# Kernel tuning notes

Hardware: AMD Instinct MI355X
Metric: run time of the kernel (lower is better)

The kernel has to match this reference:

```python
"""Hybrid bidirectional encoder trunk (2 layers) applied to two request groups with shared weights.

Inputs:
  x_prompt (BATCH, SEQ, D_MODEL), x_sample (DEC_BATCH, DEC_SEQ, D_MODEL)
  c_prompt (BATCH, D_MODEL), c_sample (DEC_BATCH, D_MODEL)  per-sequence conditioning
  followed by the learned parameters (shared by both groups).
Outputs: (y_prompt (BATCH, SEQ, D_MODEL), y_sample (DEC_BATCH, DEC_SEQ, D_MODEL)).

Layer pattern: even layers = [differential attention | GQA with qk-RMSNorm + 2-D axial rotary]
as parallel head groups behind one combined input projection and one output projection;
odd layers = 2-D neighbourhood attention with learned relative position bias.
Every token mixer and every channel mixer (gated MLP with centred depthwise conv) is a
pre-RMSNorm sub-layer modulated by adaLN shift/scale/gate from c. Final RMSNorm.
"""
import math
import jax, jax.numpy as jnp
from jax import lax

D_MODEL = 1024
BATCH = 2
SEQ = 16384
DEPTH = 2
DEC_BATCH = 8
DEC_SEQ = 2048

GRID_W = 64
HEAD_DIM = 64
N_EVEN = (DEPTH + 1) // 2
N_ODD = DEPTH // 2
DIFF_HEADS = 4
DIFF_VDIM = 2 * HEAD_DIM
GQA_HEADS = 8
GQA_KV_HEADS = 2
GQA_GROUP = GQA_HEADS // GQA_KV_HEADS
NA_HEADS = D_MODEL // HEAD_DIM
NA_KH_MAX = 8
NA_KW = 16
NA_BLOCK = GRID_W
DIFF_QK_W = DIFF_HEADS * 2 * HEAD_DIM
DIFF_V_W = DIFF_HEADS * DIFF_VDIM
GQA_Q_W = GQA_HEADS * HEAD_DIM
GQA_KV_W = GQA_KV_HEADS * HEAD_DIM
EVEN_SPLITS = [DIFF_QK_W, 2 * DIFF_QK_W, 2 * DIFF_QK_W + DIFF_V_W,
               2 * DIFF_QK_W + DIFF_V_W + GQA_Q_W,
               2 * DIFF_QK_W + DIFF_V_W + GQA_Q_W + GQA_KV_W]
EVEN_IN_W = 2 * DIFF_QK_W + DIFF_V_W + GQA_Q_W + 2 * GQA_KV_W
MIX_W = DIFF_V_W + GQA_Q_W
NA_W = NA_HEADS * HEAD_DIM
D_FF = 2816
CONV_W = 3
Q_BLOCK = 128
ROPE_THETA = 10000.0
EPS = 1e-6
SUBLN_EPS = 1e-5


def rmsnorm(x, g, eps=EPS):
    xf = x.astype(jnp.float32)
    y = xf * lax.rsqrt(jnp.mean(xf * xf, axis=-1, keepdims=True) + eps)
    return (y * g.astype(jnp.float32)).astype(x.dtype)


def rope_1d(seq, dim):
    inv = ROPE_THETA ** (-jnp.arange(0, dim, 2, dtype=jnp.float32) / dim)
    t = jnp.arange(seq, dtype=jnp.float32)
    return t[:, None] * inv[None, :]


def rope_axial(seq, dim):
    half = dim // 2
    inv = ROPE_THETA ** (-jnp.arange(0, half, 2, dtype=jnp.float32) / half)
    t = jnp.arange(seq, dtype=jnp.int32)
    row = (t // GRID_W).astype(jnp.float32)
    col = (t % GRID_W).astype(jnp.float32)
    return jnp.concatenate([row[:, None] * inv[None, :], col[:, None] * inv[None, :]], axis=-1)


def apply_rope(x, ang):
    shape = (ang.shape[0],) + (1,) * (x.ndim - 3) + (ang.shape[1],)
    cos = jnp.cos(ang).reshape(shape).astype(x.dtype)
    sin = jnp.sin(ang).reshape(shape).astype(x.dtype)
    x1, x2 = jnp.split(x, 2, axis=-1)
    return jnp.concatenate([x1 * cos - x2 * sin, x2 * cos + x1 * sin], axis=-1)


def even_mixer(h, w_in, w_out, lam_vec, subln_g, qk_g, layer_idx):
    """Parallel head groups: differential attention (A) | GQA with axial rotary (B)."""
    b, s, _ = h.shape
    nb = s // Q_BLOCK
    proj = h @ w_in
    qa, ka, va, qb, kb, vb = jnp.split(proj, EVEN_SPLITS, axis=-1)
    ang1 = rope_1d(s, HEAD_DIM)
    qa = apply_rope(qa.reshape(b, s, DIFF_HEADS, 2, HEAD_DIM), ang1)
    ka = apply_rope(ka.reshape(b, s, DIFF_HEADS, 2, HEAD_DIM), ang1)
    va = va.reshape(b, s, DIFF_HEADS, DIFF_VDIM)
    lambda_init = 0.8 - 0.6 * math.exp(-0.3 * layer_idx)
    lf = lam_vec.astype(jnp.float32)
    lam = jnp.exp(jnp.sum(lf[0] * lf[1])) - jnp.exp(jnp.sum(lf[2] * lf[3])) + lambda_init
    ang2 = rope_axial(s, HEAD_DIM)
    qb = apply_rope(rmsnorm(qb.reshape(b, s, GQA_KV_HEADS, GQA_GROUP, HEAD_DIM), qk_g[0]), ang2)
    kb = apply_rope(rmsnorm(kb.reshape(b, s, GQA_KV_HEADS, HEAD_DIM), qk_g[1]), ang2)
    vb = vb.reshape(b, s, GQA_KV_HEADS, HEAD_DIM)
    scale = HEAD_DIM ** -0.5

    def block(qs):
        qa_b, qb_b = qs
        sa = jnp.einsum('bqhcd,bkhcd->bhcqk', qa_b, ka).astype(jnp.float32) * scale
        pa = jax.nn.softmax(sa, axis=-1)
        pdiff = pa[:, :, 0] - lam * pa[:, :, 1]
        oa = jnp.einsum('bhqk,bkhe->bqhe', pdiff.astype(va.dtype), va)
        oa = rmsnorm(oa, subln_g, eps=SUBLN_EPS) * (1.0 - lambda_init)
        sb = jnp.einsum('bqngd,bknd->bngqk', qb_b, kb).astype(jnp.float32) * scale
        pb = jax.nn.softmax(sb, axis=-1)
        ob = jnp.einsum('bngqk,bknd->bqngd', pb.astype(vb.dtype), vb)
        return jnp.concatenate([oa.reshape(b, Q_BLOCK, DIFF_V_W),
                                ob.reshape(b, Q_BLOCK, GQA_Q_W)], axis=-1)

    qa_blk = qa.reshape(b, nb, Q_BLOCK, DIFF_HEADS, 2, HEAD_DIM).swapaxes(0, 1)
    qb_blk = qb.reshape(b, nb, Q_BLOCK, GQA_KV_HEADS, GQA_GROUP, HEAD_DIM).swapaxes(0, 1)
    o = lax.map(block, (qa_blk, qb_blk))
    o = o.swapaxes(0, 1).reshape(b, s, MIX_W)
    return o @ w_out


def na_indices(s):
    """Per-query neighbour indices (s, kh*NA_KW) and relative-bias indices."""
    rows = s // GRID_W
    kh = min(NA_KH_MAX, rows)
    t = jnp.arange(s, dtype=jnp.int32)
    r = t // GRID_W
    col = t % GRID_W
    rs = jnp.clip(r - kh // 2, 0, rows - kh)
    cs = jnp.clip(col - NA_KW // 2, 0, GRID_W - NA_KW)
    kr = rs[:, None, None] + jnp.arange(kh, dtype=jnp.int32)[None, :, None]
    kc = cs[:, None, None] + jnp.arange(NA_KW, dtype=jnp.int32)[None, None, :]
    idx = (kr * GRID_W + kc).reshape(s, kh * NA_KW)
    dr = kr - r[:, None, None] + (NA_KH_MAX - 1)
    dc = kc - col[:, None, None] + (NA_KW - 1)
    bias_idx = (dr * (2 * NA_KW - 1) + dc).reshape(s, kh * NA_KW)
    return idx, bias_idx


def odd_mixer(h, w_qkv, rpb, w_out):
    """2-D neighbourhood attention with learned per-head relative position bias."""
    b, s, _ = h.shape
    nb = s // NA_BLOCK
    qkv = (h @ w_qkv).reshape(b, s, 3, NA_HEADS, HEAD_DIM)
    q, k, v = qkv[:, :, 0], qkv[:, :, 1], qkv[:, :, 2]
    idx, bias_idx = na_indices(s)
    n_keys = idx.shape[-1]
    rpb_flat = rpb.reshape(NA_HEADS, -1)
    scale = HEAD_DIM ** -0.5

    def block(xs):
        q_b, idx_b, bidx_b = xs
        kg = jnp.take(k, idx_b, axis=1)
        vg = jnp.take(v, idx_b, axis=1)
        bias = rpb_flat[:, bidx_b].astype(jnp.float32)
        sc = jnp.einsum('bqhd,bqkhd->bhqk', q_b, kg).astype(jnp.float32) * scale + bias[None]
        p = jax.nn.softmax(sc, axis=-1)
        o = jnp.einsum('bhqk,bqkhd->bqhd', p.astype(v.dtype), vg)
        return o.reshape(b, NA_BLOCK, NA_W)

    q_blk = q.reshape(b, nb, NA_BLOCK, NA_HEADS, HEAD_DIM).swapaxes(0, 1)
    o = lax.map(block, (q_blk, idx.reshape(nb, NA_BLOCK, n_keys),
                        bias_idx.reshape(nb, NA_BLOCK, n_keys)))
    o = o.swapaxes(0, 1).reshape(b, s, NA_W)
    return o @ w_out


def conv_ffn(h, w_up, conv_w, conv_b, w_down):
    """Gated MLP with centred depthwise conv (width 3) over positions after the up-projection."""
    u = h @ w_up
    up = jnp.pad(u, ((0, 0), (1, 1), (0, 0)))
    u = up[:, :-2] * conv_w[0] + up[:, 1:-1] * conv_w[1] + up[:, 2:] * conv_w[2] + conv_b
    gate, val = jnp.split(u, 2, axis=-1)
    return (jax.nn.silu(gate) * val) @ w_down


def trunk(x, c, ada_w, ada_b, norm_g, even_w_in, even_w_out, diff_lambda, diff_subln_g,
          gqa_qk_g, odd_w_qkv, odd_rpb, odd_w_out, ffn_w_up, ffn_conv_w, ffn_conv_b,
          ffn_w_down, final_g):
    c_act = jax.nn.silu(c)
    for l in range(DEPTH):
        mod = c_act @ ada_w[l] + ada_b[l]
        sh1, sc1, g1, sh2, sc2, g2 = [m[:, None, :] for m in jnp.split(mod, 6, axis=-1)]
        h = rmsnorm(x, norm_g[l, 0]) * (1.0 + sc1) + sh1
        if l % 2 == 0:
            e = l // 2
            m = even_mixer(h, even_w_in[e], even_w_out[e], diff_lambda[e], diff_subln_g[e],
                           gqa_qk_g[e], l)
        else:
            o = l // 2
            m = odd_mixer(h, odd_w_qkv[o], odd_rpb[o], odd_w_out[o])
        x = x + g1 * m
        h = rmsnorm(x, norm_g[l, 1]) * (1.0 + sc2) + sh2
        x = x + g2 * conv_ffn(h, ffn_w_up[l], ffn_conv_w[l], ffn_conv_b[l], ffn_w_down[l])
    return rmsnorm(x, final_g)


def setup_inputs(seed: int = 0) -> dict:
    key = jax.random.key(seed)
    ks = jax.random.split(key, 20)
    D = D_MODEL

    def nrm(k, shape, scale):
        return jax.random.normal(k, shape, jnp.float32) * scale

    return {
        "x_prompt": nrm(ks[0], (BATCH, SEQ, D), 1.0),
        "x_sample": nrm(ks[1], (DEC_BATCH, DEC_SEQ, D), 1.0),
        "c_prompt": nrm(ks[2], (BATCH, D), 1.0),
        "c_sample": nrm(ks[3], (DEC_BATCH, D), 1.0),
        "ada_w": nrm(ks[4], (DEPTH, D, 6 * D), D ** -0.5),
        "ada_b": nrm(ks[5], (DEPTH, 6 * D), 0.02),
        "norm_g": 1.0 + nrm(ks[6], (DEPTH, 2, D), 0.02),
        "even_w_in": nrm(ks[7], (N_EVEN, D, EVEN_IN_W), D ** -0.5),
        "even_w_out": nrm(ks[8], (N_EVEN, MIX_W, D), MIX_W ** -0.5),
        "diff_lambda": nrm(ks[9], (N_EVEN, 4, HEAD_DIM), 0.1),
        "diff_subln_g": 1.0 + nrm(ks[10], (N_EVEN, DIFF_VDIM), 0.02),
        "gqa_qk_g": 1.0 + nrm(ks[11], (N_EVEN, 2, HEAD_DIM), 0.02),
        "odd_w_qkv": nrm(ks[12], (N_ODD, D, 3 * NA_W), D ** -0.5),
        "odd_rpb": nrm(ks[13], (N_ODD, NA_HEADS, 2 * NA_KH_MAX - 1, 2 * NA_KW - 1), 0.5),
        "odd_w_out": nrm(ks[14], (N_ODD, NA_W, D), NA_W ** -0.5),
        "ffn_w_up": nrm(ks[15], (DEPTH, D, 2 * D_FF), D ** -0.5),
        "ffn_conv_w": nrm(ks[16], (DEPTH, CONV_W, 2 * D_FF), CONV_W ** -0.5),
        "ffn_conv_b": nrm(ks[17], (DEPTH, 2 * D_FF), 0.02),
        "ffn_w_down": nrm(ks[18], (DEPTH, D_FF, D), D_FF ** -0.5),
        "final_g": 1.0 + nrm(ks[19], (D,), 0.02),
    }


def reference(x_prompt, x_sample, c_prompt, c_sample, ada_w, ada_b, norm_g, even_w_in,
              even_w_out, diff_lambda, diff_subln_g, gqa_qk_g, odd_w_qkv, odd_rpb, odd_w_out,
              ffn_w_up, ffn_conv_w, ffn_conv_b, ffn_w_down, final_g):
    y_prompt = trunk(x_prompt, c_prompt, ada_w, ada_b, norm_g, even_w_in, even_w_out,
                     diff_lambda, diff_subln_g, gqa_qk_g, odd_w_qkv, odd_rpb, odd_w_out,
                     ffn_w_up, ffn_conv_w, ffn_conv_b, ffn_w_down, final_g)
    y_sample = trunk(x_sample, c_sample, ada_w, ada_b, norm_g, even_w_in, even_w_out,
                     diff_lambda, diff_subln_g, gqa_qk_g, odd_w_qkv, odd_rpb, odd_w_out,
                     ffn_w_up, ffn_conv_w, ffn_conv_b, ffn_w_down, final_g)
    return (y_prompt, y_sample)
```

## Files before the change

kernel.hip:

```cpp
#include <hip/hip_runtime.h>
#include <hip/hip_cooperative_groups.h>
#include <cstdio>
namespace cg = cooperative_groups;

typedef unsigned short u16;
typedef __attribute__((ext_vector_type(8))) short bf16x8;
typedef __attribute__((ext_vector_type(16))) float f32x16;
typedef __attribute__((ext_vector_type(4))) unsigned u32x4;
typedef __attribute__((ext_vector_type(2))) unsigned u32x2;
typedef __attribute__((ext_vector_type(2))) float f32x2;
typedef __attribute__((ext_vector_type(2))) __bf16 bf16v2;

#define DI __device__ __forceinline__
#define MFMA(a, b, c) __builtin_amdgcn_mfma_f32_32x32x16_bf16((a), (b), (c), 0, 0, 0)

#ifndef ONE_LAUNCH
#define ONE_LAUNCH 1
#endif

constexpr int NTHR = 512;
constexpr int DM = 1024;
constexpr int NTOK = 49152;
constexpr int NTOK_P = 32768;
constexpr int SP = 16384, SS = 2048;
// ... 538 lines not shown
          for (int ni = 0; ni < 2; ++ni)
#pragma unroll
            for (int j = 0; j < 4; ++j) {
              u32x2 v = {pk_bf16(acc[mi][ni][4 * j], acc[mi][ni][4 * j + 1]), pk_bf16(acc[mi][ni][4 * j + 2], acc[mi][ni][4 * j + 3])};
              *(u32x2*)(wbase + mi * 32 * RS + (ni * 32 + 8 * j) * 2) = v;
            }
      }
      __syncthreads();
      {
        const int q4 = tid & 31, seg = tid >> 5;
        const int ch = nt * 128 + 4 * q4;
        const float* cw = p.ffn_conv_w + (size_t)ga.layer * 3 * 5632;
        const float* cb = p.ffn_conv_b + (size_t)ga.layer * 5632;
        float4 wg[3], wv[3];
#pragma unroll
        for (int t3 = 0; t3 < 3; ++t3) { wg[t3] = *(const float4*)(cw + t3 * 5632 + ch); wv[t3] = *(const float4*)(cw + t3 * 5632 + DFF + ch); }
        const float4 bg = *(const float4*)(cb + ch);
        const float4 bv = *(const float4*)(cb + DFF + ch);
        const char* gbase = lds + q4 * 8;
        const char* vbase = lds + 256 + q4 * 8;
        const int R0 = 1 + seg * 16;
        const int Rend = (R0 + 16 < 255) ? (R0 + 16) : 255;
        auto ld4 = [&](const char* b_, int R) -> float4 {
          const u32x2 u = *(const u32x2*)(b_ + R * RS);
          float4 f = {__uint_as_float(u.x << 16), __uint_as_float(u.x & 0xffff0000u), __uint_as_float(u.y << 16), __uint_as_float(u.y & 0xffff0000u)};
          return f;
        };
        float4 pg = ld4(gbase, R0 - 1), pvv = ld4(vbase, R0 - 1);
        float4 cg_ = ld4(gbase, R0), cv_ = ld4(vbase, R0);
        u16* Aout = (u16*)(p.ws + OFF_BIG) + (ptrdiff_t)(tokbase + pos0) * DFF + ch;
#pragma unroll 4
        for (int R = R0; R < Rend; ++R) {
          const float4 ng = ld4(gbase, R + 1), nv = ld4(vbase, R + 1);
          if (pos0 + R < S) {
            const int tflat = pos0 + R;
            const int ps = (tflat < NTOK_P) ? (tflat & (SP - 1)) : ((tflat - NTOK_P) & (SS - 1));
            const int Ss = (tflat < NTOK_P) ? SP : SS;
            const float mp = (ps == 0) ? 0.f : 1.f;
            const float mn = (ps == Ss - 1) ? 0.f : 1.f;
            float g[4], v[4];
            g[0] = mp * pg.x * wg[0].x + cg_.x * wg[1].x + mn * ng.x * wg[2].x + bg.x;
            g[1] = mp * pg.y * wg[0].y + cg_.y * wg[1].y + mn * ng.y * wg[2].y + bg.y;
            g[2] = mp * pg.z * wg[0].z + cg_.z * wg[1].z + mn * ng.z * wg[2].z + bg.z;
            g[3] = mp * pg.w * wg[0].w + cg_.w * wg[1].w + mn * ng.w * wg[2].w + bg.w;
            v[0] = mp * pvv.x * wv[0].x + cv_.x * wv[1].x + mn * nv.x * wv[2].x + bv.x;
            v[1] = mp * pvv.y * wv[0].y + cv_.y * wv[1].y + mn * nv.y * wv[2].y + bv.y;
            v[2] = mp * pvv.z * wv[0].z + cv_.z * wv[1].z + mn * nv.z * wv[2].z + bv.z;
            v[3] = mp * pvv.w * wv[0].w + cv_.w * wv[1].w + mn * nv.w * wv[2].w + bv.w;
            float a_[4];
#pragma unroll
            for (int e = 0; e < 4; ++e) a_[e] = g[e] * __builtin_amdgcn_rcpf(1.f + fexp2(-1.4426950408889634f * g[e])) * v[e];
            u32x2 ov = {pk_bf16(a_[0], a_[1]), pk_bf16(a_[2], a_[3])};
            *(u32x2*)(Aout + (ptrdiff_t)R * DFF) = ov;
          }
          pg = cg_; pvv = cv_; cg_ = ng; cv_ = nv;
        }
      }
    }
  }
}

constexpr int ATT_STAGE = 24576;
template <int DV, bool NA>
DI void flash_pass(f32x16 (&o)[DV / 32], const u16* __restrict__ Qp, const u16* __restrict__ Kb, int ldk,
                   const u16* __restrict__ Vt, int S, int tile0, int ntiles, char* lds, float cscale,
                   int wlo, int whi, const float* bias_lds, int r_w, int qc) {
  const int tid = opaque_tid(), lane = tid & 63;
  const int h = lane >> 5, r = lane & 31;
  bf16x8 q[4];
#pragma unroll
  for (int ks = 0; ks < 4; ++ks) q[ks] = *(const bf16x8*)(Qp + ks * 16 + h * 8);
#pragma unroll
  for (int mv = 0; mv < DV / 32; ++mv)
#pragma unroll
    for (int i = 0; i < 16; ++i) o[mv][i] = 0.f;
  float m_run = -INFINITY, l_run = 0.f;
  const int lr = tid >> 3, lc = tid & 7;
  const int wsw = lr * 128 + ((lc ^ ((lr >> 1) & 7)) << 4);
  u32x4 rk, rv[DV / 64];
  auto gload = [&](int ti) {
    const size_t key0 = (size_t)(tile0 + ti) * 64;
    rk = *(const u32x4*)(Kb + (key0 + lr) * ldk + lc * 8);
#pragma unroll
    for (int i = 0; i < DV / 64; ++i) rv[i] = *(const u32x4*)(Vt + (size_t)(lr + 64 * i) * S + key0 + lc * 8);
  };
  auto swrite = [&](int st) {
    char* ks_ = lds + st * ATT_STAGE;
    *(u32x4*)(ks_ + wsw) = rk;
#pragma unroll
    for (int i = 0; i < DV / 64; ++i) *(u32x4*)(ks_ + 8192 + i * 8192 + wsw) = rv[i];
  };
  const int pr = (r & 0x13) | ((r & 4) << 1) | ((r & 8) >> 1);
  const int ksw = (pr >> 1) & 7;
  const int vsw = (r >> 1) & 7;
  const int cs_ = NA ? min(max(qc - 8, 0), 48) : 0;
  __syncthreads();
  gload(0);
  swrite(0);
  if (ntiles > 1) gload(1);
  __syncthreads();
  for (int ti = 0; ti < ntiles; ++ti) {
    if (ti + 1 < ntiles) {
      swrite((ti + 1) & 1);
      if (ti + 2 < ntiles) gload(ti + 2);
    }
    const char* st = lds + (ti & 1) * ATT_STAGE;
    const bool active = !NA || ((tile0 + ti) >= wlo && (tile0 + ti) <= whi);
    if (active) {
      f32x16 s0, s1;
#pragma unroll
      for (int i = 0; i < 16; ++i) { s0[i] = 0.f; s1[i] = 0.f; }
      {
        bf16x8 ka[4], kb_[4];
#pragma unroll
        for (int ks = 0; ks < 4; ++ks) {
          const int co = ((2 * ks + h) ^ ksw) << 4;
          ka[ks] = *(const bf16x8*)(st + pr * 128 + co);
          kb_[ks] = *(const bf16x8*)(st + (32 + pr) * 128 + co);
        }
        asm volatile("" ::: "memory");
#pragma unroll
        for (int ks = 0; ks < 4; ++ks) {
          s0 = MFMA(ka[ks], q[ks], s0);
          s1 = MFMA(kb_[ks], q[ks], s1);
        }
      }
      bf16x8 vf0[2][DV / 32];
#pragma unroll
      for (int c2 = 0; c2 < 2; ++c2) {
        const int co = ((2 * c2 + h) ^ vsw) << 4;
#pragma unroll
        for (int mv = 0; mv < DV / 32; ++mv) vf0[c2][mv] = *(const bf16x8*)(st + 8192 + (mv * 32 + r) * 128 + co);
      }
      asm volatile("" ::: "memory");
      float t[32];
#pragma unroll
      for (int i = 0; i < 16; ++i) { t[i] = s0[i]; t[16 + i] = s1[i]; }
      if (NA) {
        const int kr = tile0 + ti;
        const int brow = (kr - r_w + 7) * 31;
#pragma unroll
        for (int e = 0; e < 32; ++e) {
          const int i = e & 15, j = i >> 2;
          const int kc = (e >> 4) * 32 + 16 * (j >> 1) + 8 * h + 4 * (j & 1) + (i & 3);
          const bool valid = (kc >= cs_) && (kc < cs_ + 16);
          const int bi = valid ? (brow + kc - qc + 15) : 0;
          const float bv = bias_lds[bi];
          t[e] = valid ? (t[e] + bv) : -INFINITY;
        }
      }
      float mx = t[0];
#pragma unroll
      for (int e = 1; e < 32; ++e) mx = fmaxf(mx, t[e]);
      mx = fmaxf(mx, __shfl_xor(mx, 32));
      if (__builtin_amdgcn_ballot_w64(mx > m_run + 8.f) != 0ull) {
        const float m_new = fmaxf(m_run, mx);
        const float alpha = fexp2(m_run - m_new);
        l_run *= alpha;
        m_run = m_new;
#pragma unroll
        for (int mv = 0; mv < DV / 32; ++mv)
#pragma unroll
          for (int i = 0; i < 16; ++i) o[mv][i] *= alpha;
      }
      float ls = 0.f;
#pragma unroll
      for (int e = 0; e < 32; ++e) { t[e] = fexp2(t[e] - m_run); ls += t[e]; }
      l_run += ls;
      bf16x8 pf[2][2];
#pragma unroll
      for (int kb = 0; kb < 2; ++kb)
#pragma unroll
        for (int c2 = 0; c2 < 2; ++c2) {
          const int e0 = kb * 16 + c2 * 8;
          u32x4 pw = {pk_bf16(t[e0], t[e0 + 1]), pk_bf16(t[e0 + 2], t[e0 + 3]), pk_bf16(t[e0 + 4], t[e0 + 5]), pk_bf16(t[e0 + 6], t[e0 + 7])};
          pf[kb][c2] = __builtin_bit_cast(bf16x8, pw);
        }
      bf16x8 vf1[2][DV / 32];
#pragma unroll
      for (int c2 = 0; c2 < 2; ++c2) {
        const int co = ((4 + 2 * c2 + h) ^ vsw) << 4;
#pragma unroll
        for (int mv = 0; mv < DV / 32; ++mv) vf1[c2][mv] = *(const bf16x8*)(st + 8192 + (mv * 32 + r) * 128 + co);
      }
      asm volatile("" ::: "memory");
#pragma unroll
      for (int c2 = 0; c2 < 2; ++c2)
#pragma unroll
        for (int mv = 0; mv < DV / 32; ++mv) o[mv] = MFMA(vf0[c2][mv], pf[0][c2], o[mv]);
#pragma unroll
      for (int c2 = 0; c2 < 2; ++c2)
#pragma unroll
        for (int mv = 0; mv < DV / 32; ++mv) o[mv] = MFMA(vf1[c2][mv], pf[1][c2], o[mv]);
    }
    __syncthreads();
  }
  const float lt = l_run + __shfl_xor(l_run, 32);
  const float inv = 1.f / lt;
#pragma unroll
  for (int mv = 0; mv < DV / 32; ++mv)
#pragma unroll
    for (int i = 0; i < 16; ++i) o[mv][i] *= inv;
}


DI void flash_pass_q2(f32x16 (&o)[2][2], const u16* __restrict__ Qp0, const u16* __restrict__ Qp1,
                      const u16* __restrict__ Kb, int ldk, const u16* __restrict__ Vt, int S, int ntiles, char* lds) {
  const int tid = opaque_tid(), lane = tid & 63;
  const int h = lane >> 5, r = lane & 31;
  bf16x8 q[2][4];
#pragma unroll
  for (int ks = 0; ks < 4; ++ks) {
    q[0][ks] = *(const bf16x8*)(Qp0 + ks * 16 + h * 8);
    q[1][ks] = *(const bf16x8*)(Qp1 + ks * 16 + h * 8);
  }
#pragma unroll
  for (int hq = 0; hq < 2; ++hq)
#pragma unroll
    for (int mv = 0; mv < 2; ++mv)
#pragma unroll
      for (int i = 0; i < 16; ++i) o[hq][mv][i] = 0.f;
  float m_run[2] = {-INFINITY, -INFINITY}, l_run[2] = {0.f, 0.f};
  const int lr = tid >> 3, lc = tid & 7;
  const int wsw = lr * 128 + ((lc ^ ((lr >> 1) & 7)) << 4);
  u32x4 rk, rv;
  auto gload = [&](int ti) {
    const size_t key0 = (size_t)ti * 64;
    rk = *(const u32x4*)(Kb + (key0 + lr) * ldk + lc * 8);
    rv = *(const u32x4*)(Vt + (size_t)lr * S + key0 + lc * 8);
  };
  auto swrite = [&](int st) {
    char* ks_ = lds + st * ATT_STAGE;
    *(u32x4*)(ks_ + wsw) = rk;
    *(u32x4*)(ks_ + 8192 + wsw) = rv;
  };
  const int pr = (r & 0x13) | ((r & 4) << 1) | ((r & 8) >> 1);
  const int ksw = (pr >> 1) & 7;
  const int vsw = (r >> 1) & 7;
  __syncthreads();
  gload(0);
  swrite(0);
  if (ntiles > 1) gload(1);
  __syncthreads();
  for (int ti = 0; ti < ntiles; ++ti) {
    if (ti + 1 < ntiles) {
      swrite((ti + 1) & 1);
      if (ti + 2 < ntiles) gload(ti + 2);
    }
    const char* st = lds + (ti & 1) * ATT_STAGE;
    f32x16 s[2][2];
#pragma unroll
    for (int hq = 0; hq < 2; ++hq)
#pragma unroll
      for (int kb = 0; kb < 2; ++kb)
#pragma unroll
        for (int i = 0; i < 16; ++i) s[hq][kb][i] = 0.f;
    {
      bf16x8 ka[4], kb_[4];
#pragma unroll
      for (int ks = 0; ks < 4; ++ks) {
        const int co = ((2 * ks + h) ^ ksw) << 4;
        ka[ks] = *(const bf16x8*)(st + pr * 128 + co);
        kb_[ks] = *(const bf16x8*)(st + (32 + pr) * 128 + co);
      }
      asm volatile("" ::: "memory");
#pragma unroll
      for (int ks = 0; ks < 4; ++ks) {
        s[0][0] = MFMA(ka[ks], q[0][ks], s[0][0]);
        s[0][1] = MFMA(kb_[ks], q[0][ks], s[0][1]);
        s[1][0] = MFMA(ka[ks], q[1][ks], s[1][0]);
        s[1][1] = MFMA(kb_[ks], q[1][ks], s[1][1]);
      }
    }
    bf16x8 pf[2][2][2];
#pragma unroll
    for (int hq = 0; hq < 2; ++hq) {
      float t[32];
#pragma unroll
      for (int i = 0; i < 16; ++i) { t[i] = s[hq][0][i]; t[16 + i] = s[hq][1][i]; }
      float mx = t[0];
#pragma unroll
      for (int e = 1; e < 32; ++e) mx = fmaxf(mx, t[e]);
      mx = fmaxf(mx, __shfl_xor(mx, 32));
      if (__builtin_amdgcn_ballot_w64(mx > m_run[hq] + 8.f) != 0ull) {
        const float m_new = fmaxf(m_run[hq], mx);
        const float alpha = fexp2(m_run[hq] - m_new);
        l_run[hq] *= alpha;
        m_run[hq] = m_new;
#pragma unroll
        for (int mv = 0; mv < 2; ++mv)
#pragma unroll
          for (int i = 0; i < 16; ++i) o[hq][mv][i] *= alpha;
      }
      float ls = 0.f;
#pragma unroll
      for (int e = 0; e < 32; ++e) { t[e] = fexp2(t[e] - m_run[hq]); ls += t[e]; }
      l_run[hq] += ls;
#pragma unroll
      for (int kb = 0; kb < 2; ++kb)
#pragma unroll
        for (int c2 = 0; c2 < 2; ++c2) {
          const int e0 = kb * 16 + c2 * 8;
          u32x4 pw = {pk_bf16(t[e0], t[e0 + 1]), pk_bf16(t[e0 + 2], t[e0 + 3]), pk_bf16(t[e0 + 4], t[e0 + 5]), pk_bf16(t[e0 + 6], t[e0 + 7])};
          pf[hq][kb][c2] = __builtin_bit_cast(bf16x8, pw);
        }
    }
    bf16x8 vf[2][2][2];
#pragma unroll
    for (int kb = 0; kb < 2; ++kb)
#pragma unroll
      for (int c2 = 0; c2 < 2; ++c2) {
        const int co = ((4 * kb + 2 * c2 + h) ^ vsw) << 4;
#pragma unroll
        for (int mv = 0; mv < 2; ++mv) vf[kb][c2][mv] = *(const bf16x8*)(st + 8192 + (mv * 32 + r) * 128 + co);
      }
    asm volatile("" ::: "memory");
#pragma unroll
    for (int kb = 0; kb < 2; ++kb)
#pragma unroll
      for (int c2 = 0; c2 < 2; ++c2)
#pragma unroll
        for (int mv = 0; mv < 2; ++mv) {
          o[0][mv] = MFMA(vf[kb][c2][mv], pf[0][kb][c2], o[0][mv]);
          o[1][mv] = MFMA(vf[kb][c2][mv], pf[1][kb][c2], o[1][mv]);
        }
    __syncthreads();
  }
#pragma unroll
  for (int hq = 0; hq < 2; ++hq) {
    const float lt = l_run[hq] + __shfl_xor(l_run[hq], 32);
    const float inv = 1.f / lt;
#pragma unroll
    for (int mv = 0; mv < 2; ++mv)
#pragma unroll
      for (int i = 0; i < 16; ++i) o[hq][mv][i] *= inv;
  }
}

DI void flash_pass_na(f32x16 (&o)[2], const u16* __restrict__ Qp, const u16* __restrict__ Kb, int ldk,
                      const u16* __restrict__ Vt, int S, int tile0, int ntiles, char* lds, int wlo, int whi,
                      const float* bias_lds, int qrow, int rs_q, int qcol, int cs0, int hsel) {
  const int tid = opaque_tid(), lane = tid & 63;
  const int h = lane >> 5, r = lane & 31;
  bf16x8 q[4];
#pragma unroll
  for (int ks = 0; ks < 4; ++ks) q[ks] = *(const bf16x8*)(Qp + ks * 16 + h * 8);
#pragma unroll
  for (int mv = 0; mv < 2; ++mv)
#pragma unroll
    for (int i = 0; i < 16; ++i) o[mv][i] = 0.f;
  float m_run = -1e30f, l_run = 0.f;
  const int lr = tid >> 3, lc = tid & 7;
  const int wsw = lr * 128 + ((lc ^ ((lr >> 1) & 7)) << 4);
  constexpr int NA_STAGE = 32768;
  u32x4 rk[2], rv[2];
  auto gload = [&](int ti) {
    const size_t key0 = (size_t)(tile0 + ti) * 64;
#pragma unroll
    for (int hh = 0; hh < 2; ++hh) {
      rk[hh] = *(const u32x4*)(Kb + (key0 + lr) * ldk + hh * 64 + lc * 8);
      rv[hh] = *(const u32x4*)(Vt + (size_t)(hh * 64 + lr) * S + key0 + lc * 8);
    }
  };
  auto swrite = [&](int st) {
    char* ks_ = lds + st * NA_STAGE;
#pragma unroll
    for (int hh = 0; hh < 2; ++hh) {
      *(u32x4*)(ks_ + hh * 16384 + wsw) = rk[hh];
      *(u32x4*)(ks_ + hh * 16384 + 8192 + wsw) = rv[hh];
    }
  };
  const int pr = (r & 0x13) | ((r & 4) << 1) | ((r & 8) >> 1);
  const int krow = cs0 + pr;
  const int ksw = (krow >> 1) & 7;
  const int vsw = (r >> 1) & 7;
  const int vch0 = cs0 >> 3;
  const int csq = min(max(qcol - 8, 0), 48);
  bool navalid[16];
#pragma unroll
  for (int i = 0; i < 16; ++i) {
    const int j = i >> 2;
    const int kc = cs0 + 16 * (j >> 1) + 8 * h + 4 * (j & 1) + (i & 3);
    navalid[i] = (unsigned)(kc - csq) < 16u;
  }
  const int dcb = cs0 + 8 * h - qcol + 15;
  __syncthreads();
  gload(0);
  swrite(0);
  if (ntiles > 1) gload(1);
  __syncthreads();
  for (int ti = 0; ti < ntiles; ++ti) {
    if (ti + 1 < ntiles) {
      swrite((ti + 1) & 1);
      if (ti + 2 < ntiles) gload(ti + 2);
    }
    const char* st = lds + (ti & 1) * NA_STAGE + hsel * 16384;
    const int kr = tile0 + ti;
    if (kr >= wlo && kr <= whi) {
      f32x16 s0;
#pragma unroll
      for (int i = 0; i < 16; ++i) s0[i] = 0.f;
      {
        bf16x8 ka[4];
#pragma unroll
        for (int ks = 0; ks < 4; ++ks) ka[ks] = *(const bf16x8*)(st + krow * 128 + (((2 * ks + h) ^ ksw) << 4));
        asm volatile("" ::: "memory");
#pragma unroll
        for (int ks = 0; ks < 4; ++ks) s0 = MFMA(ka[ks], q[ks], s0);
      }
      bf16x8 vf[2][2];
#pragma unroll
      for (int c2 = 0; c2 < 2; ++c2) {
        const int co = ((vch0 + 2 * c2 + h) ^ vsw) << 4;
#pragma unroll
        for (int mv = 0; mv < 2; ++mv) vf[c2][mv] = *(const bf16x8*)(st + 8192 + (mv * 32 + r) * 128 + co);
      }
      asm volatile("" ::: "memory");
      const bool rowok = (kr >= rs_q) && (kr <= rs_q + 7);
      const int bidx = rowok ? ((kr - qrow + 7) * 31 + dcb) : 64;
      float t[16];
#pragma unroll
      for (int i = 0; i < 16; ++i) {
        const int j = i >> 2;
        const int kco = 16 * (j >> 1) + 4 * (j & 1) + (i & 3);
        const bool ok = navalid[i] && rowok;
        const float bv = bias_lds[ok ? (bidx + kco) : 0];
        t[i] = ok ? (s0[i] + bv) : -INFINITY;
      }
      float mx = t[0];
#pragma unroll
      for (int e = 1; e < 16; ++e) mx = fmaxf(mx, t[e]);
      mx = fmaxf(mx, __shfl_xor(mx, 32));
      if (__builtin_amdgcn_ballot_w64(mx > m_run + 8.f) != 0ull) {
        const float m_new = fmaxf(m_run, mx);
        const float alpha = fexp2(m_run - m_new);
        l_run *= alpha;
        m_run = m_new;
#pragma unroll
        for (int mv = 0; mv < 2; ++mv)
#pragma unroll
          for (int i = 0; i < 16; ++i) o[mv][i] *= alpha;
      }
      float ls = 0.f;
#pragma unroll
      for (int e = 0; e < 16; ++e) { t[e] = fexp2(t[e] - m_run); ls += t[e]; }
      l_run += ls;
#pragma unroll
      for (int c2 = 0; c2 < 2; ++c2) {
        const int e0 = c2 * 8;
        u32x4 pw = {pk_bf16(t[e0], t[e0 + 1]), pk_bf16(t[e0 + 2], t[e0 + 3]), pk_bf16(t[e0 + 4], t[e0 + 5]), pk_bf16(t[e0 + 6], t[e0 + 7])};
        const bf16x8 pf = __builtin_bit_cast(bf16x8, pw);
#pragma unroll
        for (int mv = 0; mv < 2; ++mv) o[mv] = MFMA(vf[c2][mv], pf, o[mv]);
      }
    }
    __syncthreads();
  }
  const float lt = l_run + __shfl_xor(l_run, 32);
  const float inv = 1.f / lt;
#pragma unroll
  for (int mv = 0; mv < 2; ++mv)
#pragma unroll
    for (int i = 0; i < 16; ++i) o[mv][i] *= inv;
}

DI void phase_attn0(const Params& p, char* lds) {
  const int tid = opaque_tid(), lane = tid & 63, w = tid >> 6;
  const int h = lane >> 5, r = lane & 31;
  const u16* QK = (const u16*)(p.ws + OFF_BIG);
  const u16* VT = (const u16*)(p.ws + OFF_VT0);
  u16* O = (u16*)(p.ws + OFF_H);
  float* stash = (float*)(p.ws + OFF_STASH) + (((size_t)blockIdx.x * 8 + w) * 64 + lane) * 64;
  float lam;
  {
    const float* lf = p.diff_lambda;
    float a = lf[lane] * lf[64 + lane];
    float b = lf[128 + lane] * lf[192 + lane];
#pragma unroll
    for (int o_ = 1; o_ < 64; o_ <<= 1) { a += __shfl_xor(a, o_); b += __shfl_xor(b, o_); }
    lam = __expf(a) - __expf(b) + 0.2f;
  }
  const int total = 1536;
  const int G = gridDim.x;
  const bool dyn = ((G & 7) == 0);
  unsigned* qhead = (unsigned*)(p.ws + OFF_BAR + 256 * (1 + (blockIdx.x & 7)));
  volatile int* qslot = (volatile int*)(lds + 2 * ATT_STAGE + 4096);
  for (int it0 = 0;; ++it0) {
    int lt;
    if (dyn) {
      __syncthreads();
      if (tid == 0) *qslot = (int)__hip_atomic_fetch_add(qhead, 1u, __ATOMIC_RELAXED, __HIP_MEMORY_SCOPE_AGENT);
      __syncthreads();
      const int k = *qslot;
      const int per = G >> 3;
      const int it = k / per;
      if (it * G >= total) break;
      lt = it * G + (blockIdx.x & 7) * per + (k - it * per);
    } else {
      if (it0 * G >= total) break;
      lt = it0 * G + blockIdx.x;
    }
    if (lt >= total) continue;
    int cls, bb, head, qb, S, tokbase;
    if (lt < 512) { cls = 0; bb = lt >> 8; head = (lt >> 6) & 3; qb = lt & 63; }
    else if (lt < 1024) { int u = lt - 512; cls = 1; bb = u >> 8; head = (u >> 6) & 3; qb = u & 63; }
    else if (lt < 1280) { int u = lt - 1024; cls = 0; bb = 2 + (u >> 5); head = (u >> 3) & 3; qb = u & 7; }
    else { int u = lt - 1280; cls = 1; bb = 2 + (u >> 5); head = (u >> 3) & 3; qb = u & 7; }
    if (bb < 2) { S = SP; tokbase = bb * SP; } else { S = SS; tokbase = NTOK_P + (bb - 2) * SS; }
    const int tq = tokbase + qb * 256 + w * 32 + r;
    const u16* Kseq = QK + (size_t)tokbase * QK0_LD;
    const u16* Vseq = VT + (size_t)640 * tokbase;
    if (cls == 0) {
      f32x16 o[4];
#pragma unroll 1
      for (int comp = 0; comp < 2; ++comp) {
        const int hc = head * 2 + comp;
        flash_pass<128, false>(o, QK + (size_t)tq * QK0_LD + hc * 64, Kseq + 512 + hc * 64, QK0_LD,
                               Vseq + (size_t)(head * 128) * S, S, 0, S >> 6, lds, QK_SCALE_LOG2, 0, 0, nullptr, 0, 0);
        if (comp == 0) {
#pragma unroll
          for (int mv = 0; mv < 4; ++mv) {
#pragma unroll
            for (int i = 0; i < 4; ++i) {
              float4 v4 = {o[mv][4 * i], o[mv][4 * i + 1], o[mv][4 * i + 2], o[mv][4 * i + 3]};
              *(float4*)(stash + mv * 16 + i * 4) = v4;
            }
            asm volatile("" ::: "memory");
          }
        }
      }
      float ss = 0.f;
#pragma unroll
      for (int mv = 0; mv < 4; ++mv) {
#pragma unroll
        for (int i = 0; i < 4; ++i) {
          const float4 s4 = *(const float4*)(stash + mv * 16 + i * 4);
          float v;
          v = s4.x - lam * o[mv][4 * i]; o[mv][4 * i] = v; ss += v * v;
          v = s4.y - lam * o[mv][4 * i + 1]; o[mv][4 * i + 1] = v; ss += v * v;
          v = s4.z - lam * o[mv][4 * i + 2]; o[mv][4 * i + 2] = v; ss += v * v;
          v = s4.w - lam * o[mv][4 * i + 3]; o[mv][4 * i + 3] = v; ss += v * v;
        }
        asm volatile("" ::: "memory");
      }
      ss += __shfl_xor(ss, 32);
      const float rs = rsqrtf(ss * (1.f / 128.f) + 1e-5f) * 0.8f;
      u16* orow = O + (size_t)tq * DM + head * 128;
#pragma unroll
      for (int mv = 0; mv < 4; ++mv) {
#pragma unroll
        for (int jp = 0; jp < 2; ++jp) {
          u32x2 XY[2];
#pragma unroll
          for (int jj = 0; jj < 2; ++jj) {
            const int j = 2 * jp + jj;
            const float4 g = *(const float4*)(p.diff_subln_g + mv * 32 + 8 * j + 4 * h);
            XY[jj] = (u32x2){pk_bf16(o[mv][4 * j] * rs * g.x, o[mv][4 * j + 1] * rs * g.y),
                             pk_bf16(o[mv][4 * j + 2] * rs * g.z, o[mv][4 * j + 3] * rs * g.w)};
          }
          half_swap(XY[0], XY[1]);
          u32x4 v = {XY[0].x, XY[0].y, XY[1].x, XY[1].y};
          *(u32x4*)(orow + mv * 32 + 16 * jp + 8 * h) = v;
        }
        asm volatile("" ::: "memory");
      }
    } else {
      f32x16 o[2][2];
      const int kvh = head >> 1;
      const u16* qrow = QK + (size_t)tq * QK0_LD + 1024 + (2 * head) * 64;
      flash_pass_q2(o, qrow, qrow + 64, Kseq + 1536 + kvh * 64, QK0_LD, Vseq + (size_t)(512 + kvh * 64) * S, S, S >> 6, lds);
#pragma unroll
      for (int hq = 0; hq < 2; ++hq) {
        u16* orow = O + (size_t)tq * DM + 512 + (2 * head + hq) * 64;
#pragma unroll
        for (int mv = 0; mv < 2; ++mv)
#pragma unroll
          for (int jp = 0; jp < 2; ++jp) {
            u32x2 X = {pk_bf16(o[hq][mv][8 * jp], o[hq][mv][8 * jp + 1]), pk_bf16(o[hq][mv][8 * jp + 2], o[hq][mv][8 * jp + 3])};
            u32x2 Y = {pk_bf16(o[hq][mv][8 * jp + 4], o[hq][mv][8 * jp + 5]), pk_bf16(o[hq][mv][8 * jp + 6], o[hq][mv][8 * jp + 7])};
            half_swap(X, Y);
            u32x4 v = {X.x, X.y, Y.x, Y.y};
            *(u32x4*)(orow + mv * 32 + 16 * jp + 8 * h) = v;
          }
      }
    }
  }
}

DI void phase_na(const Params& p, char* lds) {
  const int tid = opaque_tid(), lane = tid & 63, w = tid >> 6;
  const int h = lane >> 5, r = lane & 31;
  const u16* QK = (const u16*)(p.ws + OFF_BIG);
  const u16* VT = (const u16*)(p.ws + OFF_VT1);
  u16* O = (u16*)(p.ws + OFF_H);
  float* bias = (float*)(lds + 65536);
  const int total = 3072;
  for (int it = 0; it * (int)gridDim.x < total; ++it) {
    const int lt = logical_index(it);
    if (lt >= total) continue;
    int bb, hp, r2, S, tokbase, rows;
    if (lt < 2048) { bb = lt >> 10; hp = (lt >> 7) & 7; r2 = lt & 127; S = SP; tokbase = bb * SP; rows = 256; }
    else { int u = lt - 2048; bb = 2 + (u >> 7); hp = (u >> 4) & 7; r2 = u & 15; S = SS; tokbase = NTOK_P + (bb - 2) * SS; rows = 32; }
    __syncthreads();
    for (int e = tid; e < 930; e += NTHR) {
      const int hh = (e >= 465) ? 1 : 0;
      const int k = e - 465 * hh;
      bias[hh * 512 + k] = p.odd_rpb[(2 * hp + hh) * 465 + k] * 1.4426950408889634f;
    }
    const int rp0 = r2 * 2;
    const int wlo = min(max(rp0 - 4, 0), rows - 8);
    const int whi = min(max(rp0 + 1 - 4, 0), rows - 8) + 7;
    const int ntiles = whi - wlo + 1;
    const int hsel = w >> 2;
    const int head = 2 * hp + hsel;
    const int cq = w & 3;
    const int qrow = rp0 + (r >> 4);
    const int qcol = 16 * cq + (r & 15);
    const int rs_q = min(max(qrow - 4, 0), rows - 8);
    const int cs0 = min(max(16 * cq - 8, 0), 32);
    const int tq = tokbase + qrow * 64 + qcol;
    f32x16 o[2];
    flash_pass_na(o, QK + (size_t)tq * QK1_LD + head * 64, QK + (size_t)tokbase * QK1_LD + 1024 + (2 * hp) * 64, QK1_LD,
                  VT + (size_t)1024 * tokbase + (size_t)((2 * hp) * 64) * S, S, wlo, ntiles, lds,
                  wlo, whi, bias + hsel * 512, qrow, rs_q, qcol, cs0, hsel);
    u16* orow = O + (size_t)tq * DM + head * 64;
#pragma unroll
    for (int mv = 0; mv < 2; ++mv)
#pragma unroll
      for (int jp = 0; jp < 2; ++jp) {
        u32x2 X = {pk_bf16(o[mv][8 * jp], o[mv][8 * jp + 1]), pk_bf16(o[mv][8 * jp + 2], o[mv][8 * jp + 3])};
        u32x2 Y = {pk_bf16(o[mv][8 * jp + 4], o[mv][8 * jp + 5]), pk_bf16(o[mv][8 * jp + 6], o[mv][8 * jp + 7])};
        half_swap(X, Y);
        u32x4 v = {X.x, X.y, Y.x, Y.y};
        *(u32x4*)(orow + mv * 32 + 16 * jp + 8 * h) = v;
      }
  }
}

DI void grid_barrier(unsigned* ctr, unsigned target) {
  asm volatile("s_waitcnt vmcnt(0)" ::: "memory");
  __syncthreads();
  if (threadIdx.x == 0) {
    __builtin_amdgcn_fence(__ATOMIC_RELEASE, "agent");
    asm volatile("s_waitcnt vmcnt(0)" ::: "memory");
    __hip_atomic_fetch_add(ctr, 1u, __ATOMIC_RELAXED, __HIP_MEMORY_SCOPE_AGENT);
    while (__hip_atomic_load(ctr, __ATOMIC_RELAXED, __HIP_MEMORY_SCOPE_AGENT) < target) __builtin_amdgcn_s_sleep(1);
    __builtin_amdgcn_fence(__ATOMIC_ACQUIRE, "agent");
    asm volatile("s_waitcnt vmcnt(0)" ::: "memory");
  }
  __syncthreads();
}

__global__ void __launch_bounds__(NTHR) mega(Params p, int ph0, int ph1) {
  __shared__ __attribute__((aligned(16))) char lds[LDS_BYTES];
  unsigned* bar = (unsigned*)(p.ws + OFF_BAR);
  if (ph0 == 0 && blockIdx.x == 0 && threadIdx.x < 9)
    __hip_atomic_store((unsigned*)(p.ws + OFF_BAR + 256 * threadIdx.x), 0u, __ATOMIC_RELAXED, __HIP_MEMORY_SCOPE_AGENT);
  if (ph0 == 0 && blockIdx.x == 0 && threadIdx.x >= 64 && threadIdx.x < 128) ((unsigned*)(p.ws + OFF_ZERO))[threadIdx.x - 64] = 0u;
  unsigned nbar = 0;
  for (int ph = ph0; ph < ph1; ++ph) {
    if (ph > ph0) {
      if (ph == ph0 + 1) cg::this_grid().sync();
      else { ++nbar; grid_barrier(bar, nbar * gridDim.x); }
    }
    const u16* H = (const u16*)(p.ws + OFF_H);
    u16* Hm = (u16*)(p.ws + OFF_H);
    const u16* Abuf = (const u16*)(p.ws + OFF_BIG);
    u16* Bm = (u16*)(p.ws + OFF_BIG);
    switch (ph) {
      case 0:
        for (int item = blockIdx.x; item < 6528; item += gridDim.x) phase0_item(p, item, lds);
        break;
      case 1: phase_ln(p, 0, 0, true, false, nullptr, 0, 0); break;
      case 2: { GemmArgs ga{H, DM, (const u16*)(p.ws + OFF_WT_IN), 1024, 9, 0, nullptr}; phase_gemm<EPI_INPROJ>(p, ga, lds); } break;
      case 3: phase_attn0(p, lds); break;
      case 5: phase_ln(p, 0, 1, true, false, Abuf, 0, 2048); break;
      case 6: { GemmArgs ga{H, DM, (const u16*)(p.ws + OFF_WT_UP0), 1024, 22, 0, nullptr}; phase_gemm<EPI_UP>(p, ga, lds); } break;
      case 8: phase_ln(p, 1, 0, false, false, H, 0, 5120); break;
      case 9: { GemmArgs ga{H, DM, (const u16*)(p.ws + OFF_WT_QKV), 1024, 12, 1, nullptr}; phase_gemm<EPI_QKV1>(p, ga, lds); } break;
      case 10: phase_na(p, lds); break;
      case 12: phase_ln(p, 1, 1, false, false, Abuf, 1, 2048); break;
      case 13: { GemmArgs ga{H, DM, (const u16*)(p.ws + OFF_WT_UP1), 1024, 22, 1, nullptr}; phase_gemm<EPI_UP>(p, ga, lds); } break;
      case 15: phase_ln(p, 0, 0, false, true, H, 1, 5120); break;
      case 4: case 7: case 11: case 14: {
        GemmArgs ga;
        if (ph == 4) ga = GemmArgs{H, DM, (const u16*)(p.ws + OFF_WT_OUT0), 1024, 4, 0, Bm};
        else if (ph == 7) ga = GemmArgs{Abuf, DFF, (const u16*)(p.ws + OFF_WT_DN0), 2816, 4, 0, Hm};
        else if (ph == 11) ga = GemmArgs{H, DM, (const u16*)(p.ws + OFF_WT_OUT1), 1024, 4, 1, Bm};
        else ga = GemmArgs{Abuf, DFF, (const u16*)(p.ws + OFF_WT_DN1), 2816, 4, 1, Hm};
        phase_gemm<EPI_M>(p, ga, lds);
      } break;
      default: break;
    }
  }
}

extern "C" void kernel_launch(void* const* d_in, const int* in_sizes, int n_in, void* d_out, int out_size,
                              void* d_ws, size_t ws_size, hipStream_t stream) {
  static int grid_blocks = 0;
  if (!grid_blocks) {
    int dev = 0, cus = 0, per_cu = 0;
    hipGetDevice(&dev);
    hipDeviceGetAttribute(&cus, hipDeviceAttributeMultiprocessorCount, dev);
    hipOccupancyMaxActiveBlocksPerMultiprocessor(&per_cu, mega, NTHR, 0);
    if (per_cu < 1) per_cu = 1;
    if (per_cu > 1) per_cu = 1;
    grid_blocks = cus * per_cu;
    if (grid_blocks > 256) grid_blocks = 256;
    if (grid_blocks < 1) grid_blocks = 1;
  }
  if (ws_size < WS_NEEDED) fprintf(stderr, "workspace too small: %zu < %zu\n", ws_size, (size_t)WS_NEEDED);
  Params p{};
  p.x_prompt = (const float*)d_in[0]; p.x_sample = (const float*)d_in[1];
  p.c_prompt = (const float*)d_in[2]; p.c_sample = (const float*)d_in[3];
  p.ada_w = (const float*)d_in[4]; p.ada_b = (const float*)d_in[5]; p.norm_g = (const float*)d_in[6];
  p.even_w_in = (const float*)d_in[7]; p.even_w_out = (const float*)d_in[8];
  p.diff_lambda = (const float*)d_in[9]; p.diff_subln_g = (const float*)d_in[10]; p.gqa_qk_g = (const float*)d_in[11];
  p.odd_w_qkv = (const float*)d_in[12]; p.odd_rpb = (const float*)d_in[13]; p.odd_w_out = (const float*)d_in[14];
  p.ffn_w_up = (const float*)d_in[15]; p.ffn_conv_w = (const float*)d_in[16]; p.ffn_conv_b = (const float*)d_in[17];
  p.ffn_w_down = (const float*)d_in[18]; p.final_g = (const float*)d_in[19];
  p.out = (float*)d_out;
  p.ws = (char*)d_ws;
#if ONE_LAUNCH
  int ph0 = 0, ph1 = NPHASE;
  void* args[] = {&p, &ph0, &ph1};
  hipError_t e = hipLaunchCooperativeKernel((void*)mega, dim3(grid_blocks), dim3(NTHR), args, 0, stream);
  if (e != hipSuccess) fprintf(stderr, "cooperative launch failed: %s (grid %d)\n", hipGetErrorString(e), grid_blocks);
#else
  for (int ph = 0; ph < NPHASE; ++ph) mega<<<dim3(grid_blocks), dim3(NTHR), 0, stream>>>(p, ph, ph + 1);
#endif
}
```

Before: 7.415 ms.

## Remap neighbourhood attention tiles to one head and four rows, swap cross-half max shuffle

The neighbourhood-attention phase now gives each work item a single head covering four query rows, instead of a head pair covering two rows. Warps split by row rather than by head, so each staged K/V tile is shared across more query rows and LDS staging per stage halves. Separately, the cross-half max reduction in all three flash passes uses permlane32_swap instead of a shuffle. The trade-off is that each item scans a union window of up to 11 key rows, and warps skip tiles outside their own window, so some iterations do load work without compute.

Measured after the change: 7.418 ms (median of 2 runs). Within noise of the previous version (+0.0%).

```diff
diff --git a/kernel.hip b/kernel.hip
--- a/kernel.hip
+++ b/kernel.hip
@@ -714,7 +714,12 @@
       float mx = t[0];
 #pragma unroll
       for (int e = 1; e < 32; ++e) mx = fmaxf(mx, t[e]);
-      mx = fmaxf(mx, __shfl_xor(mx, 32));
+      {
+        typedef __attribute__((ext_vector_type(2))) unsigned u2x_;
+        const unsigned mu_ = __float_as_uint(mx);
+        const u2x_ sw_ = __builtin_amdgcn_permlane32_swap(mu_, mu_, false, false);
+        mx = fmaxf(__uint_as_float(sw_.x), __uint_as_float(sw_.y));
+      }
       if (__builtin_amdgcn_ballot_w64(mx > m_run + 8.f) != 0ull) {
         const float m_new = fmaxf(m_run, mx);
         const float alpha = fexp2(m_run - m_new);
@@ -843,7 +848,12 @@
       float mx = t[0];
 #pragma unroll
       for (int e = 1; e < 32; ++e) mx = fmaxf(mx, t[e]);
-      mx = fmaxf(mx, __shfl_xor(mx, 32));
+      {
+        typedef __attribute__((ext_vector_type(2))) unsigned u2x_;
+        const unsigned mu_ = __float_as_uint(mx);
+        const u2x_ sw_ = __builtin_amdgcn_permlane32_swap(mu_, mu_, false, false);
+        mx = fmaxf(__uint_as_float(sw_.x), __uint_as_float(sw_.y));
+      }
       if (__builtin_amdgcn_ballot_w64(mx > m_run[hq] + 8.f) != 0ull) {
         const float m_new = fmaxf(m_run[hq], mx);
         const float alpha = fexp2(m_run[hq] - m_new);
@@ -901,7 +911,7 @@
 
 DI void flash_pass_na(f32x16 (&o)[2], const u16* __restrict__ Qp, const u16* __restrict__ Kb, int ldk,
                       const u16* __restrict__ Vt, int S, int tile0, int ntiles, char* lds, int wlo, int whi,
-                      const float* bias_lds, int qrow, int rs_q, int qcol, int cs0, int hsel) {
+                      const float* bias_lds, int qrow, int rs_q, int qcol, int cs0) {
   const int tid = opaque_tid(), lane = tid & 63;
   const int h = lane >> 5, r = lane & 31;
   bf16x8 q[4];
@@ -914,23 +924,16 @@
   float m_run = -1e30f, l_run = 0.f;
   const int lr = tid >> 3, lc = tid & 7;
   const int wsw = lr * 128 + ((lc ^ ((lr >> 1) & 7)) << 4);
-  constexpr int NA_STAGE = 32768;
-  u32x4 rk[2], rv[2];
+  u32x4 rk, rv;
   auto gload = [&](int ti) {
     const size_t key0 = (size_t)(tile0 + ti) * 64;
-#pragma unroll
-    for (int hh = 0; hh < 2; ++hh) {
-      rk[hh] = *(const u32x4*)(Kb + (key0 + lr) * ldk + hh * 64 + lc * 8);
-      rv[hh] = *(const u32x4*)(Vt + (size_t)(hh * 64 + lr) * S + key0 + lc * 8);
-    }
+    rk = *(const u32x4*)(Kb + (key0 + lr) * ldk + lc * 8);
+    rv = *(const u32x4*)(Vt + (size_t)lr * S + key0 + lc * 8);
   };
   auto swrite = [&](int st) {
-    char* ks_ = lds + st * NA_STAGE;
-#pragma unroll
-    for (int hh = 0; hh < 2; ++hh) {
-      *(u32x4*)(ks_ + hh * 16384 + wsw) = rk[hh];
-      *(u32x4*)(ks_ + hh * 16384 + 8192 + wsw) = rv[hh];
-    }
+    char* ks_ = lds + st * ATT_STAGE;
+    *(u32x4*)(ks_ + wsw) = rk;
+    *(u32x4*)(ks_ + 8192 + wsw) = rv;
   };
   const int pr = (r & 0x13) | ((r & 4) << 1) | ((r & 8) >> 1);
   const int krow = cs0 + pr;
@@ -956,7 +959,7 @@
       swrite((ti + 1) & 1);
       if (ti + 2 < ntiles) gload(ti + 2);
     }
-    const char* st = lds + (ti & 1) * NA_STAGE + hsel * 16384;
+    const char* st = lds + (ti & 1) * ATT_STAGE;
     const int kr = tile0 + ti;
     if (kr >= wlo && kr <= whi) {
       f32x16 s0;
@@ -992,7 +995,12 @@
       float mx = t[0];
 #pragma unroll
       for (int e = 1; e < 16; ++e) mx = fmaxf(mx, t[e]);
-      mx = fmaxf(mx, __shfl_xor(mx, 32));
+      {
+        typedef __attribute__((ext_vector_type(2))) unsigned u2x_;
+        const unsigned mu_ = __float_as_uint(mx);
+        const u2x_ sw_ = __builtin_amdgcn_permlane32_swap(mu_, mu_, false, false);
+        mx = fmaxf(__uint_as_float(sw_.x), __uint_as_float(sw_.y));
+      }
       if (__builtin_amdgcn_ballot_w64(mx > m_run + 8.f) != 0ull) {
         const float m_new = fmaxf(m_run, mx);
         const float alpha = fexp2(m_run - m_new);
@@ -1155,36 +1163,33 @@
   const u16* QK = (const u16*)(p.ws + OFF_BIG);
   const u16* VT = (const u16*)(p.ws + OFF_VT1);
   u16* O = (u16*)(p.ws + OFF_H);
-  float* bias = (float*)(lds + 65536);
+  float* bias = (float*)(lds + 2 * ATT_STAGE);
   const int total = 3072;
   for (int it = 0; it * (int)gridDim.x < total; ++it) {
     const int lt = logical_index(it);
     if (lt >= total) continue;
-    int bb, hp, r2, S, tokbase, rows;
-    if (lt < 2048) { bb = lt >> 10; hp = (lt >> 7) & 7; r2 = lt & 127; S = SP; tokbase = bb * SP; rows = 256; }
-    else { int u = lt - 2048; bb = 2 + (u >> 7); hp = (u >> 4) & 7; r2 = u & 15; S = SS; tokbase = NTOK_P + (bb - 2) * SS; rows = 32; }
+    int bb, head, r4, S, tokbase, rows;
+    if (lt < 2048) { bb = lt >> 10; head = (lt >> 6) & 15; r4 = lt & 63; S = SP; tokbase = bb * SP; rows = 256; }
+    else { int u = lt - 2048; bb = 2 + (u >> 7); head = (u >> 3) & 15; r4 = u & 7; S = SS; tokbase = NTOK_P + (bb - 2) * SS; rows = 32; }
     __syncthreads();
-    for (int e = tid; e < 930; e += NTHR) {
-      const int hh = (e >= 465) ? 1 : 0;
-      const int k = e - 465 * hh;
-      bias[hh * 512 + k] = p.odd_rpb[(2 * hp + hh) * 465 + k] * 1.4426950408889634f;
-    }
-    const int rp0 = r2 * 2;
-    const int wlo = min(max(rp0 - 4, 0), rows - 8);
-    const int whi = min(max(rp0 + 1 - 4, 0), rows - 8) + 7;
-    const int ntiles = whi - wlo + 1;
-    const int hsel = w >> 2;
-    const int head = 2 * hp + hsel;
+    for (int e = tid; e < 465; e += NTHR) bias[e] = p.odd_rpb[head * 465 + e] * 1.4426950408889634f;
+    const int rfirst = r4 * 4, rlast = r4 * 4 + 3;
+    const int rs_first = min(max(rfirst - 4, 0), rows - 8);
+    const int rs_last = min(max(rlast - 4, 0), rows - 8);
+    const int ntiles = rs_last + 8 - rs_first;
+    const int rp0 = rfirst + 2 * (w >> 2);
     const int cq = w & 3;
     const int qrow = rp0 + (r >> 4);
     const int qcol = 16 * cq + (r & 15);
     const int rs_q = min(max(qrow - 4, 0), rows - 8);
+    const int wlo = min(max(rp0 - 4, 0), rows - 8);
+    const int whi = min(max(rp0 + 1 - 4, 0), rows - 8) + 7;
     const int cs0 = min(max(16 * cq - 8, 0), 32);
     const int tq = tokbase + qrow * 64 + qcol;
     f32x16 o[2];
-    flash_pass_na(o, QK + (size_t)tq * QK1_LD + head * 64, QK + (size_t)tokbase * QK1_LD + 1024 + (2 * hp) * 64, QK1_LD,
-                  VT + (size_t)1024 * tokbase + (size_t)((2 * hp) * 64) * S, S, wlo, ntiles, lds,
-                  wlo, whi, bias + hsel * 512, qrow, rs_q, qcol, cs0, hsel);
+    flash_pass_na(o, QK + (size_t)tq * QK1_LD + head * 64, QK + (size_t)tokbase * QK1_LD + 1024 + head * 64, QK1_LD,
+                  VT + (size_t)1024 * tokbase + (size_t)(head * 64) * S, S, rs_first, ntiles, lds,
+                  wlo, whi, bias, qrow, rs_q, qcol, cs0);
     u16* orow = O + (size_t)tq * DM + head * 64;
 #pragma unroll
     for (int mv = 0; mv < 2; ++mv)
```
